# Kernel tuning notes

Hardware: AMD Instinct MI355X
Metric: run time of the kernel (lower is better)

## Reference

```python
"""Four layers of a hybrid post-norm (DeepNorm) decoder trunk.

Per layer:
  x <- LN1(alpha*x + 0.5*SwiGLU_1(x))                 macaron half-step FFN
  x <- LN2(alpha*x + Mix(x, mem))                     parallel gated token mixers
  x <- LN3(alpha*x + 0.5*SwiGLU_2(x))                 macaron half-step FFN
Mix: one combined input projection whose columns feed
  A) DSA sparse attention: relu multi-head indexer, top-k key selection, gathered MQA attention
     with a T5 relative-position bias (bias table shared by all layers),
  B) multi-head latent attention (low-rank q / kv latents, decoupled rotary key),
  C) 4-head cross-attention into 256 memory tokens,
  plus three per-channel sigmoid gates. Each branch is projected to D_MODEL, the branches are
  merged by their gates, then one output projection.
Inputs: x (BATCH, SEQ, D_MODEL), mem (BATCH, 256, D_MODEL), positions (BATCH, SEQ) int32.
Output: (BATCH, SEQ, D_MODEL).
"""
import math
import jax, jax.numpy as jnp
from jax import lax
import numpy as np

D_MODEL = 2048
BATCH = 8
SEQ = 2048
DEPTH = 4

MEM_LEN = 256
HEAD_DIM = 128
A_HEADS = 6
IDX_HEADS = 16
IDX_DIM = 64
TOPK_MAX = 256
B_HEADS = 6
Q_LORA = 512
KV_LORA = 512
NOPE_DIM = 128
ROPE_DIM = 64
V_DIM = 128
ROPE_THETA = 10000.0
C_HEADS = 4
N_BRANCH = 3
REL_BUCKETS = 32
REL_MAX_DIST = 128
D_FF = 5632
Q_BLOCK = 128
LN_EPS = 1e-5
RMS_EPS = 1e-6
DEEPNORM_ALPHA = (2 * DEPTH) ** 0.25
DEEPNORM_BETA = (8 * DEPTH) ** -0.25
A_WIDTH = A_HEADS * HEAD_DIM
B_WIDTH = B_HEADS * V_DIM
C_WIDTH = C_HEADS * HEAD_DIM
MIX_WIDTH = A_WIDTH + B_WIDTH + C_WIDTH
IN_SIZES = (A_WIDTH, HEAD_DIM, HEAD_DIM,
            IDX_HEADS * IDX_DIM, IDX_DIM, IDX_HEADS,
            Q_LORA, KV_LORA, ROPE_DIM,
            C_WIDTH,
            N_BRANCH * D_MODEL)
IN_COLS = sum(IN_SIZES)


def layer_norm(x, g, b):
    xf = x.astype(jnp.float32)
    mu = jnp.mean(xf, axis=-1, keepdims=True)
    var = jnp.mean(jnp.square(xf - mu), axis=-1, keepdims=True)
    return ((xf - mu) * lax.rsqrt(var + LN_EPS) * g + b).astype(x.dtype)


def rms_norm(x, g):
    xf = x.astype(jnp.float32)
    return (xf * lax.rsqrt(jnp.mean(jnp.square(xf), axis=-1, keepdims=True) + RMS_EPS) * g).astype(x.dtype)


def swiglu(x, w_up, w_down):
    gate, up = jnp.split(x @ w_up, 2, axis=-1)
    return (jax.nn.silu(gate) * up) @ w_down


def rope(x, cos, sin):
    x1, x2 = jnp.split(x, 2, axis=-1)
    cos = cos.astype(x.dtype)
    sin = sin.astype(x.dtype)
    return jnp.concatenate([x1 * cos - x2 * sin, x1 * sin + x2 * cos], axis=-1)


def rel_bucket(dist):
    n = jnp.maximum(dist, 0)
    max_exact = REL_BUCKETS // 2
    nf = jnp.maximum(n, 1).astype(jnp.float32)
    large = max_exact + (jnp.log(nf / max_exact) / math.log(REL_MAX_DIST / max_exact)
                         * (REL_BUCKETS - max_exact)).astype(jnp.int32)
    large = jnp.minimum(large, REL_BUCKETS - 1)
    return jnp.where(n < max_exact, n, large)


_gather_rows = jax.vmap(lambda arr, idx: arr[idx])


def dsa_attention(qa, ka, va, iq, ik, iw, pos, rel_bias):
    B, S = qa.shape[0], qa.shape[1]
    k_sel = min(TOPK_MAX, S // 4)
    n_blk = S // Q_BLOCK
    key_idx = jnp.arange(S)
    scale = HEAD_DIM ** -0.5

    def block(i):
        t0 = i * Q_BLOCK
        q = lax.dynamic_slice_in_dim(qa, t0, Q_BLOCK, axis=1)
        qi = lax.dynamic_slice_in_dim(iq, t0, Q_BLOCK, axis=1)
        wi = lax.dynamic_slice_in_dim(iw, t0, Q_BLOCK, axis=1)
        pq = lax.dynamic_slice_in_dim(pos, t0, Q_BLOCK, axis=1)
        tq = t0 + jnp.arange(Q_BLOCK)
        dots = jnp.einsum('bthd,bsd->bths', qi, ik)
        score = jnp.einsum('bth,bths->bts', wi, jax.nn.relu(dots)).astype(jnp.float32)
        causal = key_idx[None, :] <= tq[:, None]
        score = jnp.where(causal[None], score, -jnp.inf)
        _, sel = lax.top_k(score, k_sel)
        valid = sel <= tq[None, :, None]
        k_g = _gather_rows(ka, sel)
        v_g = _gather_rows(va, sel)
        p_g = _gather_rows(pos, sel)
        logits = jnp.einsum('bthd,btkd->bhtk', q, k_g).astype(jnp.float32) * scale
        bias = rel_bias[rel_bucket(pq[:, :, None] - p_g)]
        logits = logits + jnp.moveaxis(bias, -1, 1).astype(jnp.float32)
        logits = jnp.where(valid[:, None], logits, -jnp.inf)
        p = jax.nn.softmax(logits, axis=-1).astype(v_g.dtype)
        return jnp.einsum('bhtk,btkd->bthd', p, v_g)

    out = lax.map(block, jnp.arange(n_blk))
    return jnp.transpose(out, (1, 0, 2, 3, 4)).reshape(B, S, A_HEADS * HEAD_DIM)


def causal_block_attention(q, k, v, scale):
    B, S, H = q.shape[0], q.shape[1], q.shape[2]
    n_blk = S // Q_BLOCK
    key_idx = jnp.arange(S)

    def block(i):
        t0 = i * Q_BLOCK
        qb = lax.dynamic_slice_in_dim(q, t0, Q_BLOCK, axis=1)
        tq = t0 + jnp.arange(Q_BLOCK)
        logits = jnp.einsum('bthd,bshd->bhts', qb, k).astype(jnp.float32) * scale
        logits = jnp.where((key_idx[None, :] <= tq[:, None])[None, None], logits, -jnp.inf)
        p = jax.nn.softmax(logits, axis=-1).astype(v.dtype)
        return jnp.einsum('bhts,bshd->bthd', p, v)

    out = lax.map(block, jnp.arange(n_blk))
    return jnp.transpose(out, (1, 0, 2, 3, 4)).reshape(B, S, H * v.shape[-1])


def token_mixing(h, mem, pos, cos, sin, rel_bias, w_in, q_norm, kv_norm, w_uq, w_ukv,
                 w_mem_kv, w_branch, w_out):
    B, S, D = h.shape
    splits = [int(c) for c in np.cumsum(IN_SIZES)[:-1]]
    (a_q, a_k, a_v, i_q, i_k, i_w, b_cq, b_ckv, b_kr, c_q, gates) = jnp.split(h @ w_in, splits, axis=-1)

    o_a = dsa_attention(a_q.reshape(B, S, A_HEADS, HEAD_DIM), a_k, a_v,
                        i_q.reshape(B, S, IDX_HEADS, IDX_DIM), i_k,
                        i_w * (IDX_HEADS * IDX_DIM) ** -0.5, pos, rel_bias)

    q = (rms_norm(b_cq, q_norm) @ w_uq).reshape(B, S, B_HEADS, NOPE_DIM + ROPE_DIM)
    q_nope, q_rope = jnp.split(q, [NOPE_DIM], axis=-1)
    q_rope = rope(q_rope, cos[:, :, None, :], sin[:, :, None, :])
    kv = (rms_norm(b_ckv, kv_norm) @ w_ukv).reshape(B, S, B_HEADS, NOPE_DIM + V_DIM)
    k_nope, v_b = jnp.split(kv, [NOPE_DIM], axis=-1)
    k_rope = rope(b_kr, cos, sin)
    k_rope = jnp.broadcast_to(k_rope[:, :, None, :], (B, S, B_HEADS, ROPE_DIM))
    o_b = causal_block_attention(jnp.concatenate([q_nope, q_rope], axis=-1),
                                 jnp.concatenate([k_nope, k_rope], axis=-1),
                                 v_b, (NOPE_DIM + ROPE_DIM) ** -0.5)

    mk, mv = jnp.split((mem @ w_mem_kv).reshape(B, mem.shape[1], 2, C_HEADS, HEAD_DIM), 2, axis=2)
    mk, mv = mk[:, :, 0], mv[:, :, 0]
    logits = jnp.einsum('bthd,bmhd->bhtm', c_q.reshape(B, S, C_HEADS, HEAD_DIM), mk).astype(jnp.float32)
    p = jax.nn.softmax(logits * HEAD_DIM ** -0.5, axis=-1).astype(mv.dtype)
    o_c = jnp.einsum('bhtm,bmhd->bthd', p, mv).reshape(B, S, C_WIDTH)

    y = jnp.stack([o_a @ w_branch[:A_WIDTH],
                   o_b @ w_branch[A_WIDTH:A_WIDTH + B_WIDTH],
                   o_c @ w_branch[A_WIDTH + B_WIDTH:]], axis=-2)
    g = jax.nn.sigmoid(gates.reshape(B, S, N_BRANCH, D))
    return jnp.sum(g * y, axis=-2) @ w_out


def setup_inputs(seed: int = 0) -> dict:
    key = jax.random.key(seed)
    ks = jax.random.split(key, 20)

    def nrm(k, shape, scale):
        return jax.random.normal(k, shape, jnp.float32) * scale

    offset = jax.random.randint(ks[2], (BATCH, 1), 0, 1024, dtype=jnp.int32)
    positions = offset + jnp.arange(SEQ, dtype=jnp.int32)[None, :]
    beta = DEEPNORM_BETA
    return {
        'x': nrm(ks[0], (BATCH, SEQ, D_MODEL), 1.0),
        'mem': nrm(ks[1], (BATCH, MEM_LEN, D_MODEL), 1.0),
        'positions': positions,
        'rel_bias': nrm(ks[3], (REL_BUCKETS, A_HEADS), 0.5),
        'ln_g': 1.0 + nrm(ks[4], (DEPTH, 3, D_MODEL), 0.02),
        'ln_b': nrm(ks[5], (DEPTH, 3, D_MODEL), 0.02),
        'ffn1_up': nrm(ks[6], (DEPTH, D_MODEL, 2 * D_FF), D_MODEL ** -0.5),
        'ffn1_down': nrm(ks[7], (DEPTH, D_FF, D_MODEL), beta * D_FF ** -0.5),
        'w_in': nrm(ks[8], (DEPTH, D_MODEL, IN_COLS), D_MODEL ** -0.5),
        'q_norm': 1.0 + nrm(ks[9], (DEPTH, Q_LORA), 0.02),
        'kv_norm': 1.0 + nrm(ks[10], (DEPTH, KV_LORA), 0.02),
        'w_uq': nrm(ks[11], (DEPTH, Q_LORA, B_HEADS * (NOPE_DIM + ROPE_DIM)), Q_LORA ** -0.5),
        'w_ukv': nrm(ks[12], (DEPTH, KV_LORA, B_HEADS * (NOPE_DIM + V_DIM)), KV_LORA ** -0.5),
        'w_mem_kv': nrm(ks[13], (DEPTH, D_MODEL, 2 * C_WIDTH), D_MODEL ** -0.5),
        'w_branch': nrm(ks[14], (DEPTH, MIX_WIDTH, D_MODEL), beta * HEAD_DIM ** -0.5 * 0.5),
        'w_out': nrm(ks[15], (DEPTH, D_MODEL, D_MODEL), beta * D_MODEL ** -0.5),
        'ffn2_up': nrm(ks[16], (DEPTH, D_MODEL, 2 * D_FF), D_MODEL ** -0.5),
        'ffn2_down': nrm(ks[17], (DEPTH, D_FF, D_MODEL), beta * D_FF ** -0.5),
    }


def reference(x, mem, positions, rel_bias, ln_g, ln_b, ffn1_up, ffn1_down, w_in, q_norm, kv_norm,
              w_uq, w_ukv, w_mem_kv, w_branch, w_out, ffn2_up, ffn2_down):
    inv_freq = ROPE_THETA ** (-jnp.arange(0, ROPE_DIM, 2, dtype=jnp.float32) / ROPE_DIM)
    ang = positions.astype(jnp.float32)[..., None] * inv_freq
    cos, sin = jnp.cos(ang), jnp.sin(ang)
    for l in range(DEPTH):
        x = layer_norm(DEEPNORM_ALPHA * x + 0.5 * swiglu(x, ffn1_up[l], ffn1_down[l]), ln_g[l, 0], ln_b[l, 0])
        mix = token_mixing(x, mem, positions, cos, sin, rel_bias, w_in[l], q_norm[l], kv_norm[l],
                           w_uq[l], w_ukv[l], w_mem_kv[l], w_branch[l], w_out[l])
        x = layer_norm(DEEPNORM_ALPHA * x + mix, ln_g[l, 1], ln_b[l, 1])
        x = layer_norm(DEEPNORM_ALPHA * x + 0.5 * swiglu(x, ffn2_up[l], ffn2_down[l]), ln_g[l, 2], ln_b[l, 2])
    return x
```

## Files before the change

### kernel.hip

```cpp
#include <hip/hip_runtime.h>
#include <cstdio>
#include <cstdint>

#ifndef REP_UP
#define REP_UP 1
#endif
#ifndef REP_GA
#define REP_GA 1
#endif
#ifndef REP_PRO
#define REP_PRO 1
#endif
#ifndef REP_LN
#define REP_LN 1
#endif
#ifndef REP_BA
#define REP_BA 1
#endif
#ifndef REP_IDX
#define REP_IDX 1
#endif
#ifndef ONE_LAUNCH
#define ONE_LAUNCH 1
#endif
// ... 239 lines not shown
}

typedef f32x4 Acc[2][2][4][2];
struct EpiBase { __device__ __forceinline__ void mid(Acc&, const Unit&, int, int, int, int, int) const {} };
struct EpiSwiglu : EpiBase {
    static constexpr bool PERM = true;
    half_t* H; int ldh;
    __device__ __forceinline__ void operator()(const Acc& acc, const Unit& u, int wr, int wc, int fr, int fq) const {
        const int row0 = u.pm * BM + wr * 64 + fr, col0 = u.pn * 128 + wc * 32 + 8 * fq;
#pragma unroll
        for (int ai = 0; ai < 2; ++ai)
#pragma unroll
            for (int m = 0; m < 4; ++m) {
                half_t* rowp = H + (size_t)(row0 + ai * HALF + m * 16) * ldh + col0;
                float o[8];
#pragma unroll
                for (int n = 0; n < 2; ++n)
#pragma unroll
                    for (int j = 0; j < 4; ++j) { const float gt = acc[ai][0][m][n][j], up = acc[ai][1][m][n][j]; o[n * 4 + j] = gt * fast_sigmoid(gt) * up; }
                u32x4 w; w.x = pkh(o[0], o[1]); w.y = pkh(o[2], o[3]); w.z = pkh(o[4], o[5]); w.w = pkh(o[6], o[7]);
                *(u32x4*)rowp = w;
            }
    }
};
struct EpiResid16 : EpiBase {
    static constexpr bool PERM = true;
    const half_t* X; half_t* O; float alpha, coef;
    __device__ __forceinline__ void operator()(const Acc& acc, const Unit& u, int wr, int wc, int fr, int fq) const {
        const int row0 = u.pm * BM + wr * 64 + fr, col0 = u.pn * BM + wc * 32 + 8 * fq;
        h16x8 xv[2][2];
#pragma unroll
        for (int bj = 0; bj < 2; ++bj) xv[0][bj] = *(const h16x8*)(X + (size_t)row0 * D + col0 + bj * HALF);
#pragma unroll
        for (int i = 0; i < 8; ++i) { const int ai = i >> 2, m = i & 3; const size_t off = (size_t)(row0 + ai * HALF + m * 16) * D + col0;
            if (i + 1 < 8) { const size_t offn = (size_t)(row0 + ((i + 1) >> 2) * HALF + ((i + 1) & 3) * 16) * D + col0;
#pragma unroll
                for (int bj = 0; bj < 2; ++bj) xv[(i + 1) & 1][bj] = *(const h16x8*)(X + offn + bj * HALF); }
#pragma unroll
            for (int bj = 0; bj < 2; ++bj) { const h16x8 x = xv[i & 1][bj]; const f32x4 a0 = acc[ai][bj][m][0], a1 = acc[ai][bj][m][1];
                u32x4 w; w.x = pkh((float)x[0] * alpha + a0[0] * coef, (float)x[1] * alpha + a0[1] * coef); w.y = pkh((float)x[2] * alpha + a0[2] * coef, (float)x[3] * alpha + a0[3] * coef);
                w.z = pkh((float)x[4] * alpha + a1[0] * coef, (float)x[5] * alpha + a1[1] * coef); w.w = pkh((float)x[6] * alpha + a1[2] * coef, (float)x[7] * alpha + a1[3] * coef);
                *(u32x4*)(O + off + bj * HALF) = w; }
            asm volatile("" ::: "memory"); }
    }
};
struct EpiH16 : EpiBase {
    static constexpr bool PERM = true;
    half_t* O; int ldc; int sig_from;
    __device__ __forceinline__ void operator()(const Acc& acc, const Unit& u, int wr, int wc, int fr, int fq) const {
        const int row0 = u.pm * BM + wr * 64 + fr, col0 = u.pn * BM + wc * 32 + 8 * fq;
        const bool sg = u.pn >= sig_from;
#pragma unroll
        for (int ai = 0; ai < 2; ++ai)
#pragma unroll
            for (int m = 0; m < 4; ++m) { half_t* rowp = O + (size_t)(row0 + ai * HALF + m * 16) * ldc + col0;
#pragma unroll
                for (int bj = 0; bj < 2; ++bj) { f32x4 v0 = acc[ai][bj][m][0], v1 = acc[ai][bj][m][1];
                    if (sg) {
#pragma unroll
                        for (int j = 0; j < 4; ++j) { v0[j] = fast_sigmoid(v0[j]); v1[j] = fast_sigmoid(v1[j]); } }
                    u32x4 w; w.x = pkh(v0[0], v0[1]); w.y = pkh(v0[2], v0[3]); w.z = pkh(v1[0], v1[1]); w.w = pkh(v1[2], v1[3]);
                    *(u32x4*)(rowp + bj * HALF) = w; } }
    }
};
template <int MODE> struct EpiBranch : EpiBase {
    static constexpr bool PERM = false;
    const half_t* G; int ldg; float* T; half_t* O;
    __device__ __forceinline__ void operator()(const Acc& acc, const Unit& u, int wr, int wc, int fr, int fq) const {
        const int row0 = u.pm * BM + wr * 64 + fr, col0 = u.pn * BM + wc * 32 + 4 * fq;
#pragma unroll
        for (int ai = 0; ai < 2; ++ai)
#pragma unroll
            for (int m = 0; m < 4; ++m) { const int row = row0 + ai * HALF + m * 16; const size_t off = (size_t)row * D + col0;
#pragma unroll
                for (int bj = 0; bj < 2; ++bj)
#pragma unroll
                    for (int n = 0; n < 2; ++n) { const int co = bj * HALF + n * 16;
                        const h16x4 gv = *(const h16x4*)(G + (size_t)row * ldg + col0 + co);
                        f32x4 v = acc[ai][bj][m][n]; v[0] *= (float)gv[0]; v[1] *= (float)gv[1]; v[2] *= (float)gv[2]; v[3] *= (float)gv[3];
                        if (MODE >= 1) v += *(const f32x4*)(T + off + co);
                        if (MODE <= 1) *(f32x4*)(T + off + co) = v;
                        else { u32x2 w; w.x = pkh(v[0], v[1]); w.y = pkh(v[2], v[3]); *(u32x2*)(O + off + co) = w; } }
                asm volatile("" ::: "memory"); }
    }
};
}

enum { PX_X16 = 0, PX_R1, PX_PRELN, PX_OCAT, PX_QB, PX_KVB, PX_LATN, PX_KROPE, PX_TMPF, PX_SEL, PX_CS, PX_MEMKV, PX_LUT, PX_SELM, PX_MEM16, PX_WMEM, PX_GSUM, PX_N };
enum { LWX_UP1 = 0, LWX_DN1, LWX_IN, LWX_UQ, LWX_UKV, LWX_BR, LWX_OUT, LWX_UP2, LWX_DN2, LWX_N };
struct Args { const void* in[18]; float* out; unsigned char* ws; unsigned char* p[PX_N]; unsigned char* lw[DEPTH][LWX_N]; int ph_lo, ph_hi; };
struct Frame {
    LAS unsigned char* lds;
    int tid, lane, wave, G, gw, NGW;
    unsigned char* ws;
};

__device__ __forceinline__ Frame make_frame(int wave) {
    extern __shared__ __attribute__((aligned(16))) unsigned char lds_raw[];
    Frame F; F.lds = (LAS unsigned char*)lds_raw; F.wave = __builtin_amdgcn_readfirstlane(wave); asm volatile("" : "+s"(F.wave)); F.lane = lane_id(); F.tid = F.wave * 64 + F.lane;
    F.G = gridDim.x; F.gw = blockIdx.x * NWAVES + F.wave; F.NGW = F.G * NWAVES; F.ws = nullptr; return F;
}
typedef const struct Args __attribute__((address_space(4))) CArgs;
__device__ __forceinline__ int map_col(int kind, int n, float& scale) {
    scale = 1.f;
    if (kind == 0) return n;
    if (kind == 1) { if (n < DFF) return 256 * (n >> 7) + (n & 127); const int q = n - DFF; return 256 * (q >> 7) + 128 + (q & 127); }
    if (n < 2112) return n;
    if (n < 2128) { scale = 1.0f / 32.0f; return n + 64; }
    if (n < 3152) return n + 176;
    if (n < 3216) return n - 1040;
    return n + 112;
}
__device__ __forceinline__ void transpose_item(const float* W, int K, int N, half_t* WT, int kind, LAS float* scr, int item, int lane) {
    const int nblk = (N + 31) / 32, kb = item / nblk, nb = item % nblk, k0 = 64 * kb, n0 = 32 * nb;
    const int nl = (n0 + (lane & 31) < N) ? n0 + (lane & 31) : N - 1;
#pragma unroll 8
    for (int i = 0; i < 32; ++i) { const int kk = 2 * i + (lane >> 5); scr[kk * 33 + (lane & 31)] = W[(size_t)(k0 + kk) * N + nl]; }
    LDS_WAIT(); asm volatile("" ::: "memory");
    const int c = lane & 7;
#pragma unroll
    for (int j = 0; j < 4; ++j) { const int nn = (lane >> 3) + 8 * j; const int n = n0 + nn;
        if (n < N) { float sc; const int dr = map_col(kind, n, sc); const LAS float* s = scr + (8 * c) * 33 + nn;
            u32x4 o; o.x = pkh(s[0 * 33] * sc, s[1 * 33] * sc); o.y = pkh(s[2 * 33] * sc, s[3 * 33] * sc); o.z = pkh(s[4 * 33] * sc, s[5 * 33] * sc); o.w = pkh(s[6 * 33] * sc, s[7 * 33] * sc);
            *(u32x4*)(WT + (size_t)dr * K + k0 + 8 * c) = o; } }
    LDS_WAIT(); asm volatile("" ::: "memory");
}
__device__ __forceinline__ void cvt_f32_to_h16(const float* src, half_t* dst, size_t n8, size_t i0, size_t stride) {
    for (size_t i = i0; i < n8; i += stride) { const f32x4 a = *(const f32x4*)(src + i * 8), b = *(const f32x4*)(src + i * 8 + 4);
        u32x4 o; o.x = pkh(a[0], a[1]); o.y = pkh(a[2], a[3]); o.z = pkh(b[0], b[1]); o.w = pkh(b[2], b[3]); *(u32x4*)(dst + i * 8) = o; }
}

__device__ __forceinline__ void sincos_f32arg(float ang, float& c, float& s) {
    const double x = (double)ang; const double k = __builtin_rint(x * 0.15915494309189535); const double r = x - k * 6.283185307179586; const double r2 = r * r;
    double ts = r, sn = r, tc = 1.0, cn = 1.0;
#pragma unroll 1
    for (int i = 1; i <= 14; ++i) { ts *= -r2 / (double)((2 * i) * (2 * i + 1)); sn += ts; tc *= -r2 / (double)((2 * i - 1) * (2 * i)); cn += tc; }
    c = (float)cn; s = (float)sn;
}
#define PRO_JOB(Wp, Kv, Nv, WTp, kindv) do { const float* _W = (Wp); half_t* _WT = (WTp); const int _nitems = ((Kv) / 64) * (((Nv) + 31) / 32); \
    for (int it = F.gw; it < _nitems; it += F.NGW) transpose_item(_W, (Kv), (Nv), _WT, (kindv), scr, it, F.lane); } while (0)
__device__ __forceinline__ void phase_prologue(const Frame& F0, const Args __attribute__((address_space(4)))* argsp) {
    Frame F = F0; asm volatile("" : "+v"(F.lane)); asm volatile("" : "+s"(F.gw));
#define args (*argsp)
    LAS float* scr = (LAS float*)(F.lds + F.wave * 16384);
    unsigned char* ws = F.ws;
#pragma unroll 1
    for (int l = 0; l < DEPTH; ++l) {
        unsigned char* lw = ws + WS_W + (size_t)l * LW_END;
        PRO_JOB((const float*)args.in[6] + (size_t)l * D * 2 * DFF, D, 2 * DFF, (half_t*)(lw + LW_UP1), 1);
        PRO_JOB((const float*)args.in[7] + (size_t)l * DFF * D, DFF, D, (half_t*)(lw + LW_DN1), 0);
        PRO_JOB((const float*)args.in[8] + (size_t)l * D * IN_COLS, D, IN_COLS, (half_t*)(lw + LW_IN), 2);
        PRO_JOB((const float*)args.in[11] + (size_t)l * QL * 1152, QL, 1152, (half_t*)(lw + LW_UQ), 0);
        PRO_JOB((const float*)args.in[12] + (size_t)l * KVL * 1536, KVL, 1536, (half_t*)(lw + LW_UKV), 0);
        PRO_JOB((const float*)args.in[14] + (size_t)l * D * D, D, D, (half_t*)(lw + LW_BR), 0);
        PRO_JOB((const float*)args.in[15] + (size_t)l * D * D, D, D, (half_t*)(lw + LW_OUT), 0);
        PRO_JOB((const float*)args.in[16] + (size_t)l * D * 2 * DFF, D, 2 * DFF, (half_t*)(lw + LW_UP2), 1);
        PRO_JOB((const float*)args.in[17] + (size_t)l * DFF * D, DFF, D, (half_t*)(lw + LW_DN2), 0);
        PRO_JOB((const float*)args.in[13] + (size_t)l * D * 1024, D, 1024, (half_t*)(ws + WS_WMEM) + (size_t)l * 1024 * D, 0);
        { u32x4 z = {0u, 0u, 0u, 0u}; const size_t gt = (size_t)F.gw * 64 + F.lane, gs = (size_t)F.NGW * 64;
          u32x4* p1 = (u32x4*)((half_t*)(lw + LW_IN) + (size_t)2192 * D); for (size_t i = gt; i < (size_t)112 * D / 8; i += gs) p1[i] = z;
          u32x4* p2 = (u32x4*)((half_t*)(lw + LW_UQ) + (size_t)1152 * QL); for (size_t i = gt; i < (size_t)128 * QL / 8; i += gs) p2[i] = z; }
    }
    const size_t gt = (size_t)F.gw * 64 + F.lane, gs = (size_t)F.NGW * 64;
    cvt_f32_to_h16((const float*)args.in[0], (half_t*)(ws + WS_X16), (size_t)M * D / 8, gt, gs);
    cvt_f32_to_h16((const float*)args.in[1], (half_t*)(ws + WS_MEM16), (size_t)BATCH * MEML * D / 8, gt, gs);
    { const int* pos = (const int*)args.in[2]; float* cs = (float*)(ws + WS_CS);
// ... 300 lines not shown
    const half_t* k0; int k0_ld, k0_hs;
    const half_t* k1; int k1_ld;
    const half_t* v; int v_ld, v_hs;
    half_t* o; int o_ld, o_off;
    int nheads, kv_rows;
    float scale; const float* cs;
    const unsigned long long* selm; const int* pos; const float* relb; const int* lut;
    int rev;
};
template <int DQK, bool CAUSAL, int MODE>
__device__ __forceinline__ void phase_attn_mfma(const Frame& F0, const AttnSrc& T) {
    Frame F = F0; asm volatile("" : "+v"(F.lane)); asm volatile("" : "+v"(F.tid)); asm volatile("" : "+s"(F.wave));
    constexpr int NKS = DQK / 16, KROWB = (DQK == 192) ? 400 : 272, VROWB = 320, KBYTES = 64 * KROWB, VBYTES = 64 * VROWB, BUF = KBYTES + VBYTES + 256;
    constexpr int KPT = DQK / 64, VPT = 2;
    constexpr int BL_OFF = 2 * BUF;
    static_assert(2 * BUF + 1024 <= RING_BYTES, "attention LDS");
    const int lane = F.lane, hh = lane >> 5, l31 = lane & 31, wave = F.wave, tid = F.tid;
    int bid = T.rev ? (int)(gridDim.x - 1 - blockIdx.x) : (int)blockIdx.x; asm volatile("" : "+s"(bid));
    LAS unsigned char* lds = F.lds;
    const float c = T.scale * 1.4426950408889634f;
    const int nbh = BATCH * T.nheads, nunits = nbh * 8;
    const int sr = tid >> 3, sp0 = tid & 7;
    const int trofs = (4 * hh + ((lane & 15) >> 2)) * VROWB + (16 * ((lane >> 4) & 1) + 4 * (lane & 3)) * 2;
    const int kofs = l31 * KROWB + 16 * hh;
#pragma unroll 1
    for (int round = 0;; ++round) {
        int u;
        if (CAUSAL && F.G == 256 && nunits == 384) { if (round == 0) u = bid; else if (round == 1 && bid >= 128) u = 511 - bid; else break; }
        else { u = bid + round * F.G; if (u >= nunits) break; }
        const int qblk = CAUSAL ? 7 - u / nbh : u / nbh; const int bh = u % nbh; const int b = bh / T.nheads, h = bh % T.nheads;
        const int R0 = 256 * qblk + 32 * wave;
        const size_t mrow = (size_t)b * SEQ + R0 + l31;
        h16x8 qf[NKS];
        { const half_t* qp = T.q + mrow * T.q_ld + h * T.q_hs + 8 * hh;
#pragma unroll
          for (int ks = 0; ks < NKS; ++ks) qf[ks] = *(const h16x8*)(qp + 16 * ks); }
        if (DQK == 192) {
            const float* csr = T.cs + mrow * 64;
#pragma unroll
            for (int a = 0; a < 2; ++a)
#pragma unroll
                for (int j = 0; j < 8; ++j) { const int idx = 16 * a + 8 * hh + j; const float cv = csr[idx], sv = csr[32 + idx]; const float x1 = (float)qf[8 + a][j], x2 = (float)qf[10 + a][j];
                    qf[8 + a][j] = (half_t)(x1 * cv - x2 * sv); qf[10 + a][j] = (half_t)(x1 * sv + x2 * cv); }
        }
        f32x16 o[4];
#pragma unroll
        for (int dt = 0; dt < 4; ++dt)
#pragma unroll
            for (int r = 0; r < 16; ++r) o[dt][r] = 0.f;
        float mrun = -1e30f, lsum = 0.f;
        const int ntiles = CAUSAL ? 4 * (qblk + 1) : T.kv_rows / 64;
        const int my_last = CAUSAL ? 4 * qblk + (wave >> 1) : ntiles - 1;
        const size_t kvrow0 = (size_t)b * T.kv_rows;
        u32x4 kreg[KPT], vreg[VPT], preg;
        int posq = 0, posq_min = 0; unsigned long long wnext = 0ull; const unsigned long long* selrow = nullptr;
        if (MODE == 1) { posq = T.pos[mrow]; posq_min = posq;
#pragma unroll
            for (int of = 1; of < 64; of <<= 1) { const int other = xshfl_i(posq_min, of, lane); posq_min = other < posq_min ? other : posq_min; }
            selrow = T.selm + mrow * 32; wnext = selrow[0]; }
#define ATT_ISSUE(j) do { const size_t row = kvrow0 + 64 * (j) + sr; const half_t* pk0 = T.k0 + row * T.k0_ld + h * T.k0_hs + 8 * sp0; const half_t* pk1 = (DQK == 192) ? T.k1 + row * T.k1_ld + 8 * sp0 : pk0; \
            const half_t* pv = T.v + row * T.v_ld + h * T.v_hs + 8 * sp0; \
            _Pragma("unroll") for (int k = 0; k < KPT; ++k) kreg[k] = (k < 2) ? *(const u32x4*)(pk0 + 64 * k) : *(const u32x4*)(pk1); \
            _Pragma("unroll") for (int k = 0; k < VPT; ++k) vreg[k] = *(const u32x4*)(pv + 64 * k); \
            if (MODE == 1) preg = *(const u32x4*)(T.pos + kvrow0 + 64 * (j) + 4 * (tid & 15)); } while (0)
#define ATT_WRITE(buf) do { LAS unsigned char* wb = lds + (buf) * BUF + sp0 * 16; _Pragma("unroll") for (int k = 0; k < KPT; ++k) *(LAS u32x4*)(wb + sr * KROWB + k * 128) = kreg[k]; \
        _Pragma("unroll") for (int k = 0; k < VPT; ++k) *(LAS u32x4*)(wb + KBYTES + sr * VROWB + k * 128) = vreg[k]; \
        if (MODE == 1) { if (tid < 16) *(LAS u32x4*)(lds + (buf) * BUF + KBYTES + VBYTES + tid * 16) = preg; } } while (0)
        __syncthreads();
        if (MODE == 1) { if (tid <= 128) ((LAS float*)(lds + BL_OFF))[tid] = T.relb[T.lut[tid] * A_HEADS + h] * 1.4426950408889634f; }
        ATT_ISSUE(0); ATT_WRITE(0);
        __syncthreads();
        const float bl31 = (MODE == 1) ? ((const LAS float*)(lds + BL_OFF))[128] : 0.f;
#pragma unroll 1
        for (int j = 0; j < ntiles; ++j) {
            const int buf = j & 1;
            if (j + 1 < ntiles) ATT_ISSUE(j + 1);
            if (j <= my_last) {
                LAS unsigned char* kb = lds + buf * BUF;
                unsigned long long wsel = 0ull;
                if (MODE == 1) { wsel = wnext; if (j < my_last) wnext = selrow[j + 1]; }
                f32x16 s0, s1;
#pragma unroll
                for (int r = 0; r < 16; ++r) { s0[r] = 0.f; s1[r] = 0.f; }
#pragma unroll
                for (int ks = 0; ks < NKS; ++ks) {
                    const h16x8 a0 = *(const LAS h16x8*)(kb + kofs + ks * 32), a1 = *(const LAS h16x8*)(kb + kofs + 32 * KROWB + ks * 32);
                    s0 = __builtin_amdgcn_mfma_f32_32x32x16_f16(a0, qf[ks], s0, 0, 0, 0);
                    s1 = __builtin_amdgcn_mfma_f32_32x32x16_f16(a1, qf[ks], s1, 0, 0, 0);
                }
                if (MODE == 1) {
                    const LAS int* pk = (const LAS int*)(kb + KBYTES + VBYTES);
                    int pkmax = pk[lane];
#pragma unroll
                    for (int of = 1; of < 64; of <<= 1) { const int other = xshfl_i(pkmax, of, lane); pkmax = other > pkmax ? other : pkmax; }
                    if (posq_min - pkmax >= 128) {
#pragma unroll
                        for (int r = 0; r < 16; ++r) { s0[r] = s0[r] * c + bl31; s1[r] = s1[r] * c + bl31; }
                    } else {
                        const LAS float* bl = (const LAS float*)(lds + BL_OFF);
#pragma unroll
                        for (int g = 0; g < 4; ++g) {
                            const i32x4 pa = *(const LAS i32x4*)(pk + 8 * g + 4 * hh), pb = *(const LAS i32x4*)(pk + 32 + 8 * g + 4 * hh);
                            const int pav[4] = {pa[0], pa[1], pa[2], pa[3]}, pbv[4] = {pb[0], pb[1], pb[2], pb[3]};
#pragma unroll
                            for (int e = 0; e < 4; ++e) { int d0 = posq - pav[e]; d0 = d0 < 0 ? 0 : (d0 > 128 ? 128 : d0); int d1 = posq - pbv[e]; d1 = d1 < 0 ? 0 : (d1 > 128 ? 128 : d1);
                                s0[4 * g + e] = s0[4 * g + e] * c + bl[d0]; s1[4 * g + e] = s1[4 * g + e] * c + bl[d1]; }
                        }
                    }
                    const unsigned wl = (unsigned)(wsel >> (4 * hh)), wh = (unsigned)(wsel >> (32 + 4 * hh));
#pragma unroll
                    for (int r = 0; r < 16; ++r) { const unsigned bitc = 1u << (8 * (r >> 2) + (r & 3)); if (!(wl & bitc)) s0[r] = -INFINITY; if (!(wh & bitc)) s1[r] = -INFINITY; }
                } else {
#pragma unroll
                    for (int r = 0; r < 16; ++r) { s0[r] *= c; s1[r] *= c; }
                    if (CAUSAL && j == my_last) {
                        const int qi = R0 + l31, k0i = 64 * j + 4 * hh;
#pragma unroll
                        for (int r = 0; r < 16; ++r) { const int key = k0i + 8 * (r >> 2) + (r & 3); if (key > qi) s0[r] = -INFINITY; if (key + 32 > qi) s1[r] = -INFINITY; }
                    }
                }
                float mx = fmaxf(s0[0], s1[0]);
#pragma unroll
                for (int r = 1; r < 16; ++r) mx = fmaxf(mx, fmaxf(s0[r], s1[r]));
                mx = fmaxf(mx, xshfl_f(mx, 32, lane));
                const float mnew = fmaxf(mrun, mx); const float alpha = __builtin_amdgcn_exp2f(mrun - mnew); mrun = mnew;
                float ps = 0.f;
#pragma unroll
                for (int r = 0; r < 16; ++r) { s0[r] = __builtin_amdgcn_exp2f(s0[r] - mnew); s1[r] = __builtin_amdgcn_exp2f(s1[r] - mnew); ps += s0[r] + s1[r]; }
                lsum = lsum * alpha + ps;
#pragma unroll
                for (int dt = 0; dt < 4; ++dt)
#pragma unroll
                    for (int r = 0; r < 16; ++r) o[dt][r] *= alpha;
                h16x8 pf[4];
#pragma unroll
                for (int sp = 0; sp < 4; ++sp)
#pragma unroll
                    for (int j2 = 0; j2 < 8; ++j2) pf[sp][j2] = (half_t)((sp >> 1) ? s1[8 * (sp & 1) + j2] : s0[8 * (sp & 1) + j2]);
                LAS unsigned char* vb = kb + KBYTES + trofs;
#pragma unroll
                for (int sp = 0; sp < 4; ++sp)
#pragma unroll
                    for (int dt = 0; dt < 4; ++dt) {
                        const h16x4 x = lds_tr_read(vb + sp * 16 * VROWB + dt * 64), y = lds_tr_read(vb + (sp * 16 + 8) * VROWB + dt * 64);
                        h16x8 av; av[0] = x[0]; av[1] = x[1]; av[2] = x[2]; av[3] = x[3]; av[4] = y[0]; av[5] = y[1]; av[6] = y[2]; av[7] = y[3];
                        o[dt] = __builtin_amdgcn_mfma_f32_32x32x16_f16(av, pf[sp], o[dt], 0, 0, 0);
                    }
            }
            if (j + 1 < ntiles) ATT_WRITE(buf ^ 1);
            __syncthreads();
        }
#undef ATT_ISSUE
#undef ATT_WRITE
        const float ltot = lsum + xshfl_f(lsum, 32, lane); const float inv = 1.0f / ltot;
        half_t* op = T.o + mrow * T.o_ld + T.o_off + h * 128 + 4 * hh;
#pragma unroll
        for (int dt = 0; dt < 4; ++dt)
#pragma unroll
            for (int g = 0; g < 4; ++g) { u32x2 w; w.x = pkh(o[dt][4 * g] * inv, o[dt][4 * g + 1] * inv); w.y = pkh(o[dt][4 * g + 2] * inv, o[dt][4 * g + 3] * inv);
                *(u32x2*)(op + 32 * dt + 8 * g) = w; }
    }
    __syncthreads();
}

constexpr int NP = 13, NPH = 2 + DEPTH * NP;
#define P_X16 ((half_t*)ap->p[PX_X16])
#define P_PROJ ((half_t*)ap->p[PX_R1])
#define P_H16 ((half_t*)ap->p[PX_R1])
#define P_PRE16 ((half_t*)ap->p[PX_PRELN])
#define P_GSUM ((half_t*)ap->p[PX_GSUM])
#define P_OCAT ((half_t*)ap->p[PX_OCAT])
#define P_QB ((half_t*)ap->p[PX_QB])
#define P_KVB ((half_t*)ap->p[PX_KVB])
#define P_LATN ((half_t*)ap->p[PX_LATN])
#define P_KROPE ((half_t*)ap->p[PX_KROPE])
#define P_TMPF ((float*)ap->p[PX_TMPF])
#define P_SEL ((unsigned short*)ap->p[PX_SEL])
#define P_CS ((const float*)ap->p[PX_CS])
#define P_MEMKV ((half_t*)ap->p[PX_MEMKV])
#define P_LUT ((const int*)ap->p[PX_LUT])
#define P_LWP(k) ((const half_t*)ap->lw[l][k])
#define PH_NOINLINE static __device__ __attribute__((noinline))
static __device__ __forceinline__ void ph_prologue(CArgs* ap, int wv) { Frame F = make_frame(wv); F.ws = ap->ws; for (int rep = 0; rep < REP_PRO; ++rep) phase_prologue(F, ap); }
PH_NOINLINE void ph_ln(CArgs* ap, int l, int which, int wv) {
    Frame F = make_frame(wv); unsigned char* ws = ap->ws;
    for (int rep = 0; rep < REP_LN; ++rep) phase_ln(F, P_PRE16, (const float*)ap->in[4] + (size_t)(l * 3 + which) * D, (const float*)ap->in[5] + (size_t)(l * 3 + which) * D, P_X16, (l == DEPTH - 1 && which == 2) ? ap->out : nullptr);
}
PH_NOINLINE void ph_p5(CArgs* ap, int l, int wv) {
    Frame F = make_frame(wv); unsigned char* ws = ap->ws;
    phase_p5(F, P_PROJ, (const float*)ap->in[9] + (size_t)l * QL, (const float*)ap->in[10] + (size_t)l * KVL, P_LATN, P_KROPE, P_CS, P_SEL);
}
static __device__ __forceinline__ void ph_indexer(CArgs* ap, int wv) {
    Frame F = make_frame(wv); unsigned char* ws = ap->ws;
    for (int rep = 0; rep < REP_IDX; ++rep) phase_indexer(F, P_PROJ, P_SEL, (unsigned long long*)ap->p[PX_SELM]);
}
static __device__ __forceinline__ void ph_attn_a(CArgs* ap, int wv) {
    Frame F = make_frame(wv); unsigned char* ws = ap->ws;
    AttnSrc T; T.q = P_PROJ + PC_AQ; T.q_ld = PROJ_LD; T.q_hs = 128; T.k0 = P_PROJ + PC_AK; T.k0_ld = PROJ_LD; T.k0_hs = 0; T.k1 = nullptr; T.k1_ld = 0;
    T.v = P_PROJ + PC_AV; T.v_ld = PROJ_LD; T.v_hs = 0; T.o = P_OCAT; T.o_ld = D; T.o_off = 0; T.nheads = A_HEADS; T.kv_rows = SEQ; T.scale = 0.08838834764831845f; T.cs = nullptr;
    T.selm = (const unsigned long long*)ap->p[PX_SELM]; T.pos = (const int*)ap->in[2]; T.relb = (const float*)ap->in[3]; T.lut = P_LUT; T.rev = 0;
    phase_attn_mfma<128, true, 1>(F, T);
}
static __device__ __forceinline__ void ph_attn_c(CArgs* ap, int l, int wv) {
    Frame F = make_frame(wv); unsigned char* ws = ap->ws;
    AttnSrc T; T.q = P_PROJ + PC_CQ; T.q_ld = PROJ_LD; T.q_hs = 128; T.k0 = P_MEMKV + (size_t)l * 1024; T.k0_ld = 4096; T.k0_hs = 128; T.k1 = nullptr; T.k1_ld = 0;
    T.v = P_MEMKV + (size_t)l * 1024 + 512; T.v_ld = 4096; T.v_hs = 128; T.o = P_OCAT; T.o_ld = D; T.o_off = 1536; T.nheads = C_HEADS; T.kv_rows = MEML; T.scale = 0.08838834764831845f; T.cs = nullptr;
    T.selm = nullptr; T.pos = nullptr; T.relb = nullptr; T.lut = nullptr; T.rev = 0;
    phase_attn_mfma<128, false, 0>(F, T);
}
static __device__ __forceinline__ void ph_attn_b(CArgs* ap, int wv) {
    Frame F = make_frame(wv); unsigned char* ws = ap->ws;
    AttnSrc T; T.q = P_QB; T.q_ld = QB_LD; T.q_hs = 192; T.k0 = P_KVB; T.k0_ld = KVB_LD; T.k0_hs = 256; T.k1 = P_KROPE; T.k1_ld = ROPE;
    T.v = P_KVB + 128; T.v_ld = KVB_LD; T.v_hs = 256; T.o = P_OCAT; T.o_ld = D; T.o_off = 768; T.nheads = B_HEADS; T.kv_rows = SEQ; T.scale = 0.07216878364870322f; T.cs = P_CS;
    T.selm = nullptr; T.pos = nullptr; T.relb = nullptr; T.lut = nullptr; T.rev = 1;
    for (int rep = 0; rep < REP_BA; ++rep) phase_attn_mfma<192, true, 0>(F, T);
}
#define SITE_PTRS() CArgs* ap = kap; asm volatile("" : "+s"(ap)); unsigned char* ws = ap->ws; (void)ws
__global__ void __launch_bounds__(NTHREADS, 2) fwd_kernel(Args args) {
    extern __shared__ __attribute__((aligned(16))) unsigned char lds_raw[];
    CArgs* kap = (CArgs*)__builtin_amdgcn_kernarg_segment_ptr();
    LAS unsigned char* const lds = (LAS unsigned char*)lds_raw;
    const int G = gridDim.x;
    const int wv = __builtin_amdgcn_readfirstlane((int)threadIdx.x >> 6);
    int wv0_ = wv; asm volatile("" : "+s"(wv0_)); const int tid0 = wv0_ * 64 + lane_id();
    volatile LAS unsigned* ctl_l = (volatile LAS unsigned*)(lds + LDSCTL_OFF);
    for (int u = tid0; u < (LDS_BYTES - LDSCTL_OFF) / 4; u += NTHREADS) ctl_l[u] = 0u;
    __syncthreads();
    const int lo = args.ph_lo, hi = args.ph_hi;
    XcdBarrier bar; bar.bar = (unsigned*)(args.ws + WS_CTL) + CW_BAR; bar.x = 0; bar.st = ctl_l + 8; bar.wave = wv;
    if (hi - lo > 1) {
        bar = xcd_barrier_post((unsigned*)(args.ws + WS_CTL) + CW_BAR, ctl_l + 8, wv);
        if (tid0 == 0) { unsigned nloc, nx; xcd_barrier_complete(bar.bar, bar.x, nloc, nx); bar.st[0] = nloc; bar.st[1] = nx; }
        __syncthreads();
    }
#define IN(k) (lo <= (k) && (k) < hi)
#define SEAM(k) do { if (IN((k) + 1)) xcd_barrier(bar); } while (0)

    if (IN(0)) { SITE_PTRS(); ph_prologue(ap, wv); SEAM(0); }
    if (IN(1)) {
        SITE_PTRS();
        pg8::Gemm g{(const half_t*)ap->p[PX_MEM16], (const half_t*)ap->p[PX_WMEM], D, D, D}; pg8::StaticOrder S; S.init(BATCH * MEML, 4096, G, (int)blockIdx.x);
        pg8::EpiH16 E; E.O = P_MEMKV; E.ldc = 4096; E.sig_from = 1 << 30;
        pg8::gemm_phase(lds, g, S, E, wv);
        SEAM(1);
    }
#pragma unroll 1
    for (int l = 0; l < DEPTH; ++l) {
        const int p0 = 2 + l * NP;
        if (p0 + NP <= lo || p0 >= hi) continue;
        if (IN(p0 + 0)) {
            SITE_PTRS();
            pg8::Gemm g{P_X16, P_LWP(LWX_UP1), D, D, D}; pg8::StaticOrder S; S.init(M, 2 * DFF, G, (int)blockIdx.x);
            pg8::EpiSwiglu E; E.H = P_H16; E.ldh = DFF;
            for (int rep = 0; rep < REP_UP; ++rep) pg8::gemm_phase(lds, g, S, E, wv);
            SEAM(p0 + 0);
        }
        if (IN(p0 + 1)) {
            SITE_PTRS();
            pg8::Gemm g{P_H16, P_LWP(LWX_DN1), DFF, DFF, DFF}; pg8::StaticOrder S; S.init(M, D, G, (int)blockIdx.x);
            pg8::EpiResid16 E; E.X = P_X16; E.O = P_PRE16; E.alpha = ALPHA; E.coef = 0.5f;
            pg8::gemm_phase(lds, g, S, E, wv); SEAM(p0 + 1);
        }
        if (IN(p0 + 2)) { ph_ln(kap, l, 0, wv); SEAM(p0 + 2); }
        if (IN(p0 + 3)) {
            SITE_PTRS();
            pg8::Gemm g{P_X16, P_LWP(LWX_IN), D, D, D}; pg8::StaticOrder S; S.init(M, PROJ_LD, G, (int)blockIdx.x);
            pg8::EpiH16 E; E.O = P_PROJ; E.ldc = PROJ_LD; E.sig_from = PC_GATES / 256;
            pg8::gemm_phase(lds, g, S, E, wv); SEAM(p0 + 3);
        }
        if (IN(p0 + 4)) { ph_p5(kap, l, wv); { SITE_PTRS(); ph_indexer(ap, wv); } SEAM(p0 + 4); }
        if (IN(p0 + 5)) {
            { SITE_PTRS(); pg8::Gemm g{P_LATN, P_LWP(LWX_UQ), LATN_LD, QL, QL}; pg8::StaticOrder S; S.init(M, QB_LD, G, (int)blockIdx.x);
              pg8::EpiH16 E; E.O = P_QB; E.ldc = QB_LD; E.sig_from = 1 << 30; pg8::gemm_phase(lds, g, S, E, wv); }
            { SITE_PTRS(); pg8::Gemm g{P_LATN + 512, P_LWP(LWX_UKV), LATN_LD, KVL, KVL}; pg8::StaticOrder S; S.init(M, KVB_LD, G, (int)blockIdx.x);
              pg8::EpiH16 E; E.O = P_KVB; E.ldc = KVB_LD; E.sig_from = 1 << 30; pg8::gemm_phase(lds, g, S, E, wv); }
            SEAM(p0 + 5);
        }
        if (IN(p0 + 6)) {
            { SITE_PTRS(); ph_attn_a(ap, wv); } { SITE_PTRS(); ph_attn_c(ap, l, wv); } { SITE_PTRS(); ph_attn_b(ap, wv); }
            SEAM(p0 + 6);
        }
        if (IN(p0 + 7)) {
            { SITE_PTRS(); pg8::Gemm g{P_OCAT, P_LWP(LWX_BR), D, D, 768}; pg8::StaticOrder S; S.init(M, D, G, (int)blockIdx.x);
              pg8::EpiBranch<0> E; E.G = P_PROJ + PC_GATES; E.ldg = PROJ_LD; E.T = P_TMPF; E.O = P_GSUM; pg8::gemm_phase(lds, g, S, E, wv); }
            { SITE_PTRS(); pg8::Gemm g{P_OCAT + 768, P_LWP(LWX_BR) + 768, D, D, 768}; pg8::StaticOrder S; S.init(M, D, G, (int)blockIdx.x);
              pg8::EpiBranch<1> E; E.G = P_PROJ + PC_GATES + D; E.ldg = PROJ_LD; E.T = P_TMPF; E.O = P_GSUM; pg8::gemm_phase(lds, g, S, E, wv); }
            { SITE_PTRS(); pg8::Gemm g{P_OCAT + 1536, P_LWP(LWX_BR) + 1536, D, D, 512}; pg8::StaticOrder S; S.init(M, D, G, (int)blockIdx.x);
              pg8::EpiBranch<2> E; E.G = P_PROJ + PC_GATES + 2 * D; E.ldg = PROJ_LD; E.T = P_TMPF; E.O = P_GSUM; pg8::gemm_phase(lds, g, S, E, wv); }
            SEAM(p0 + 7);
        }
        if (IN(p0 + 8)) {
            SITE_PTRS();
            pg8::Gemm g{P_GSUM, P_LWP(LWX_OUT), D, D, D}; pg8::StaticOrder S; S.init(M, D, G, (int)blockIdx.x);
            pg8::EpiResid16 E; E.X = P_X16; E.O = P_PRE16; E.alpha = ALPHA; E.coef = 1.0f;
            pg8::gemm_phase(lds, g, S, E, wv); SEAM(p0 + 8);
        }
        if (IN(p0 + 9)) { ph_ln(kap, l, 1, wv); SEAM(p0 + 9); }
        if (IN(p0 + 10)) {
            SITE_PTRS();
            pg8::Gemm g{P_X16, P_LWP(LWX_UP2), D, D, D}; pg8::StaticOrder S; S.init(M, 2 * DFF, G, (int)blockIdx.x);
            pg8::EpiSwiglu E; E.H = P_H16; E.ldh = DFF;
            for (int rep = 0; rep < REP_UP; ++rep) pg8::gemm_phase(lds, g, S, E, wv);
            SEAM(p0 + 10);
        }
        if (IN(p0 + 11)) {
            SITE_PTRS();
            pg8::Gemm g{P_H16, P_LWP(LWX_DN2), DFF, DFF, DFF}; pg8::StaticOrder S; S.init(M, D, G, (int)blockIdx.x);
            pg8::EpiResid16 E; E.X = P_X16; E.O = P_PRE16; E.alpha = ALPHA; E.coef = 0.5f;
            pg8::gemm_phase(lds, g, S, E, wv); SEAM(p0 + 11);
        }
        if (IN(p0 + 12)) { ph_ln(kap, l, 2, wv); SEAM(p0 + 12); }
    }
#undef IN
#undef SEAM
}

extern "C" void kernel_launch(void* const* d_in, const int* in_sizes, int n_in, void* d_out, int out_size, void* d_ws, size_t ws_size, hipStream_t stream) {
    static int grid = 0;
    if (grid == 0) {
        if (n_in != 18 || out_size != M * D || ws_size < WS_END) { fprintf(stderr, "kernel_launch: unexpected shapes (n_in %d out %d ws %zu need %zu)\n", n_in, out_size, ws_size, (size_t)WS_END); grid = -1; return; }
        int dev = 0, cus = 0, per_cu = 0;
        if (hipGetDevice(&dev) != hipSuccess || hipDeviceGetAttribute(&cus, hipDeviceAttributeMultiprocessorCount, dev) != hipSuccess) { grid = -1; return; }
        if (hipFuncSetAttribute((const void*)fwd_kernel, hipFuncAttributeMaxDynamicSharedMemorySize, LDS_BYTES) != hipSuccess) { fprintf(stderr, "kernel_launch: hipFuncSetAttribute failed\n"); grid = -1; return; }
        if (hipOccupancyMaxActiveBlocksPerMultiprocessor(&per_cu, (const void*)fwd_kernel, NTHREADS, LDS_BYTES) != hipSuccess || per_cu < 1) { fprintf(stderr, "kernel_launch: occupancy query says %d\n", per_cu); }
        (void)hipGetLastError();
        grid = cus;
    }
    if (grid < 0) return;
    (void)hipMemsetAsync((char*)d_ws + WS_CTL, 0, CTL_ZERO_BYTES, stream);
    Args a{};
    for (int i = 0; i < 18; ++i) a.in[i] = d_in[i];
    a.out = (float*)d_out; a.ws = (unsigned char*)d_ws;
    { unsigned char* w = (unsigned char*)d_ws;
      a.p[PX_X16] = w + WS_X16; a.p[PX_R1] = w + WS_R1; a.p[PX_PRELN] = w + WS_R1 + R1_PRELN; a.p[PX_OCAT] = w + WS_OCAT; a.p[PX_QB] = w + WS_QB; a.p[PX_KVB] = w + WS_KVB; a.p[PX_LATN] = w + WS_LATN;
      a.p[PX_KROPE] = w + WS_KROPE; a.p[PX_TMPF] = w + WS_TMP; a.p[PX_SEL] = w + WS_SEL; a.p[PX_CS] = w + WS_CS; a.p[PX_MEMKV] = w + WS_MEMKV; a.p[PX_LUT] = w + WS_LUT; a.p[PX_SELM] = w + WS_SELM;
      a.p[PX_MEM16] = w + WS_MEM16; a.p[PX_WMEM] = w + WS_WMEM; a.p[PX_GSUM] = w + WS_GSUM;
      const size_t lwo[LWX_N] = {LW_UP1, LW_DN1, LW_IN, LW_UQ, LW_UKV, LW_BR, LW_OUT, LW_UP2, LW_DN2};
      for (int l = 0; l < DEPTH; ++l) for (int k = 0; k < LWX_N; ++k) a.lw[l][k] = w + WS_W + (size_t)l * LW_END + lwo[k]; }
#if ONE_LAUNCH
    a.ph_lo = 0; a.ph_hi = NPH;
    hipLaunchKernelGGL(fwd_kernel, dim3(grid), dim3(NTHREADS), LDS_BYTES, stream, a);
#else
    for (int p = 0; p < NPH; ++p) { a.ph_lo = p; a.ph_hi = p + 1; hipLaunchKernelGGL(fwd_kernel, dim3(grid), dim3(NTHREADS), LDS_BYTES, stream, a); }
#endif
}
```

Baseline: 14.29 ms.

## Fuse branch GEMMs into one gated GEMM, add lazy softmax rescale and MFMA priority

The three per-branch projection GEMMs, each round-tripping an fp32 temporary, become one K=2048 GEMM. Gating is applied mid-accumulation by rescaling the accumulator at the branch boundaries with the ratio of consecutive gates, so the temporary buffer traffic disappears. The attention inner loop now skips the running-max rescale unless the max grows by more than a threshold, and raises wave priority around MFMA blocks. The gate-ratio trick needs a clamp on tiny gates and may lose precision, and the lazy rescale lets exponents grow up to 2^8 before renormalising.

```diff
diff --git a/kernel.hip b/kernel.hip
--- a/kernel.hip
+++ b/kernel.hip
@@ -345,6 +345,49 @@
                         if (MODE <= 1) *(f32x4*)(T + off + co) = v;
                         else { u32x2 w; w.x = pkh(v[0], v[1]); w.y = pkh(v[2], v[3]); *(u32x2*)(O + off + co) = w; } }
                 asm volatile("" ::: "memory"); }
+    }
+};
+struct EpiGate {
+    static constexpr bool PERM = false;
+    const half_t* G; int ldg; half_t* O; int t1, t2;
+    __device__ __forceinline__ static float gfl(half_t g) { return fmaxf((float)g, 5.9604645e-8f); }
+    __device__ __forceinline__ void mid(Acc& acc, const Unit& u, int t, int wr, int wc, int fr, int fq) const {
+        if (t != t1 && t != t2) return;
+        const half_t* Gn = G + (t == t1 ? 0 : D);
+        int row0 = u.pm * BM + wr * 64 + fr, col0 = u.pn * BM + wc * 32 + 4 * fq;
+        asm volatile("" : "+v"(row0), "+v"(col0));
+#pragma unroll
+        for (int i2 = 0; i2 < 4; ++i2) {
+            const int ai = i2 >> 1, mb = (i2 & 1) * 2;
+            h16x4 gn[2][4], gd[2][4];
+#pragma unroll
+            for (int mm = 0; mm < 2; ++mm) { const half_t* gp = Gn + (size_t)(row0 + ai * HALF + (mb + mm) * 16) * ldg + col0;
+#pragma unroll
+                for (int bj = 0; bj < 2; ++bj)
+#pragma unroll
+                    for (int n = 0; n < 2; ++n) { gn[mm][bj * 2 + n] = *(const h16x4*)(gp + bj * HALF + n * 16); gd[mm][bj * 2 + n] = *(const h16x4*)(gp + D + bj * HALF + n * 16); } }
+#pragma unroll
+            for (int mm = 0; mm < 2; ++mm)
+#pragma unroll
+                for (int bj = 0; bj < 2; ++bj)
+#pragma unroll
+                    for (int n = 0; n < 2; ++n)
+#pragma unroll
+                        for (int e = 0; e < 4; ++e) acc[ai][bj][mb + mm][n][e] *= gfl(gn[mm][bj * 2 + n][e]) * __builtin_amdgcn_rcpf(gfl(gd[mm][bj * 2 + n][e]));
+            asm volatile("" ::: "memory");
+        }
+    }
+    __device__ __forceinline__ void operator()(const Acc& acc, const Unit& u, int wr, int wc, int fr, int fq) const {
+        const int row0 = u.pm * BM + wr * 64 + fr, col0 = u.pn * BM + wc * 32 + 4 * fq;
+#pragma unroll
+        for (int ai = 0; ai < 2; ++ai)
+#pragma unroll
+            for (int m = 0; m < 4; ++m) { const int row = row0 + ai * HALF + m * 16; const half_t* gp = G + 2 * D + (size_t)row * ldg + col0;
+#pragma unroll
+                for (int bj = 0; bj < 2; ++bj)
+#pragma unroll
+                    for (int n = 0; n < 2; ++n) { const int co = bj * HALF + n * 16; const h16x4 gv = *(const h16x4*)(gp + co); const f32x4 v = acc[ai][bj][m][n];
+                        u32x2 w; w.x = pkh(v[0] * gfl(gv[0]), v[1] * gfl(gv[1])); w.y = pkh(v[2] * gfl(gv[2]), v[3] * gfl(gv[3])); *(u32x2*)(O + (size_t)row * D + col0 + co) = w; } }
     }
 };
 }
@@ -811,12 +854,14 @@
                 f32x16 s0, s1;
 #pragma unroll
                 for (int r = 0; r < 16; ++r) { s0[r] = 0.f; s1[r] = 0.f; }
+                __builtin_amdgcn_s_setprio(1);
 #pragma unroll
                 for (int ks = 0; ks < NKS; ++ks) {
                     const h16x8 a0 = *(const LAS h16x8*)(kb + kofs + ks * 32), a1 = *(const LAS h16x8*)(kb + kofs + 32 * KROWB + ks * 32);
                     s0 = __builtin_amdgcn_mfma_f32_32x32x16_f16(a0, qf[ks], s0, 0, 0, 0);
                     s1 = __builtin_amdgcn_mfma_f32_32x32x16_f16(a1, qf[ks], s1, 0, 0, 0);
                 }
+                __builtin_amdgcn_s_setprio(0);
                 if (MODE == 1) {
                     const LAS int* pk = (const LAS int*)(kb + KBYTES + VBYTES);
                     int pkmax = pk[lane];
@@ -852,21 +897,24 @@
 #pragma unroll
                 for (int r = 1; r < 16; ++r) mx = fmaxf(mx, fmaxf(s0[r], s1[r]));
                 mx = fmaxf(mx, xshfl_f(mx, 32, lane));
-                const float mnew = fmaxf(mrun, mx); const float alpha = __builtin_amdgcn_exp2f(mrun - mnew); mrun = mnew;
+                if (!__all(mx <= mrun + 8.0f)) {
+                    const float mnew = fmaxf(mrun, mx); const float alpha = __builtin_amdgcn_exp2f(mrun - mnew); mrun = mnew; lsum *= alpha;
+#pragma unroll
+                    for (int dt = 0; dt < 4; ++dt)
+#pragma unroll
+                        for (int r = 0; r < 16; ++r) o[dt][r] *= alpha;
+                }
                 float ps = 0.f;
 #pragma unroll
-                for (int r = 0; r < 16; ++r) { s0[r] = __builtin_amdgcn_exp2f(s0[r] - mnew); s1[r] = __builtin_amdgcn_exp2f(s1[r] - mnew); ps += s0[r] + s1[r]; }
-                lsum = lsum * alpha + ps;
-#pragma unroll
-                for (int dt = 0; dt < 4; ++dt)
-#pragma unroll
-                    for (int r = 0; r < 16; ++r) o[dt][r] *= alpha;
+                for (int r = 0; r < 16; ++r) { s0[r] = __builtin_amdgcn_exp2f(s0[r] - mrun); s1[r] = __builtin_amdgcn_exp2f(s1[r] - mrun); ps += s0[r] + s1[r]; }
+                lsum += ps;
                 h16x8 pf[4];
 #pragma unroll
                 for (int sp = 0; sp < 4; ++sp)
 #pragma unroll
                     for (int j2 = 0; j2 < 8; ++j2) pf[sp][j2] = (half_t)((sp >> 1) ? s1[8 * (sp & 1) + j2] : s0[8 * (sp & 1) + j2]);
                 LAS unsigned char* vb = kb + KBYTES + trofs;
+                __builtin_amdgcn_s_setprio(1);
 #pragma unroll
                 for (int sp = 0; sp < 4; ++sp)
 #pragma unroll
@@ -875,6 +923,7 @@
                         h16x8 av; av[0] = x[0]; av[1] = x[1]; av[2] = x[2]; av[3] = x[3]; av[4] = y[0]; av[5] = y[1]; av[6] = y[2]; av[7] = y[3];
                         o[dt] = __builtin_amdgcn_mfma_f32_32x32x16_f16(av, pf[sp], o[dt], 0, 0, 0);
                     }
+                __builtin_amdgcn_s_setprio(0);
             }
             if (j + 1 < ntiles) ATT_WRITE(buf ^ 1);
             __syncthreads();
@@ -1010,12 +1059,9 @@
             SEAM(p0 + 6);
         }
         if (IN(p0 + 7)) {
-            { SITE_PTRS(); pg8::Gemm g{P_OCAT, P_LWP(LWX_BR), D, D, 768}; pg8::StaticOrder S; S.init(M, D, G, (int)blockIdx.x);
-              pg8::EpiBranch<0> E; E.G = P_PROJ + PC_GATES; E.ldg = PROJ_LD; E.T = P_TMPF; E.O = P_GSUM; pg8::gemm_phase(lds, g, S, E, wv); }
-            { SITE_PTRS(); pg8::Gemm g{P_OCAT + 768, P_LWP(LWX_BR) + 768, D, D, 768}; pg8::StaticOrder S; S.init(M, D, G, (int)blockIdx.x);
-              pg8::EpiBranch<1> E; E.G = P_PROJ + PC_GATES + D; E.ldg = PROJ_LD; E.T = P_TMPF; E.O = P_GSUM; pg8::gemm_phase(lds, g, S, E, wv); }
-            { SITE_PTRS(); pg8::Gemm g{P_OCAT + 1536, P_LWP(LWX_BR) + 1536, D, D, 512}; pg8::StaticOrder S; S.init(M, D, G, (int)blockIdx.x);
-              pg8::EpiBranch<2> E; E.G = P_PROJ + PC_GATES + 2 * D; E.ldg = PROJ_LD; E.T = P_TMPF; E.O = P_GSUM; pg8::gemm_phase(lds, g, S, E, wv); }
+            SITE_PTRS(); pg8::Gemm g{P_OCAT, P_LWP(LWX_BR), D, D, D}; pg8::StaticOrder S; S.init(M, D, G, (int)blockIdx.x);
+            pg8::EpiGate E; E.G = P_PROJ + PC_GATES; E.ldg = PROJ_LD; E.O = P_GSUM; E.t1 = 768 / 64; E.t2 = 1536 / 64;
+            pg8::gemm_phase(lds, g, S, E, wv);
             SEAM(p0 + 7);
         }
         if (IN(p0 + 8)) {
```

Measured after the change: 14.11 ms. Within noise of the previous version (-1.3%).
